# Performance work log

Hardware: AMD Instinct MI355X
Metric: run time of the kernel (lower is better)

The kernel has to match this reference:

```python
import math
import jax, jax.numpy as jnp
from jax import lax
import numpy as np

D_MODEL = 1024
BATCH = 8
SEQ = 8192
DEPTH = 2

CTX_LEN = 256
GRID_W = 64
EPS = 1e-6
ROPE_BASE = 10000.0
Q_BLOCK = 128
f32 = jnp.float32

H_A = 4
DH_A = 64
DV_A = 2 * DH_A
A_W = H_A * DV_A
H_B = 4
DH_B = 128
B_W = H_B * DH_B
GDN_CHUNK = 64
CONV_K = 5
H_C = 8
DH_C = 128
WIN_R = 8
WIN_C = 16
MIX_ODD = H_C * DH_C

MIX_EVEN = A_W + B_W
EVEN_IN = 3 * A_W + 4 * B_W + 4 * H_B
EVEN_CUTS = [A_W, 2 * A_W, 3 * A_W, 3 * A_W + 3 * B_W, 3 * A_W + 4 * B_W]
FF_HIDDEN = ((8 * D_MODEL // 3 + 255) // 256) * 256
N_EVEN = (DEPTH + 1) // 2
N_ODD = DEPTH // 2


def rms_norm(x, gain):
    xf = x.astype(f32)
    y = xf * lax.rsqrt(jnp.mean(xf * xf, axis=-1, keepdims=True) + EPS)
    return (y * gain.astype(f32)).astype(x.dtype)


def l2_norm(x):
    return x * lax.rsqrt(jnp.sum(x * x, axis=-1, keepdims=True) + EPS)


def heads(t, n):
    b, l, _ = t.shape
    return t.reshape(b, l, n, -1).transpose(0, 2, 1, 3)


def merge_heads(t):
    b, h, l, d = t.shape
    return t.transpose(0, 2, 1, 3).reshape(b, l, h * d)


def axial_rope(l, dim):
    n_freq = dim // 4
    inv = ROPE_BASE ** (-jnp.arange(n_freq, dtype=f32) / n_freq)
    t = jnp.arange(l)
    row = (t // GRID_W).astype(f32)
    col = (t % GRID_W).astype(f32)
    ang = jnp.concatenate([row[:, None] * inv, col[:, None] * inv], axis=-1)
    return jnp.cos(ang), jnp.sin(ang)


def apply_rope(x, cos, sin):
    xf = x.astype(f32).reshape(*x.shape[:-1], x.shape[-1] // 2, 2)
    x0, x1 = xf[..., 0], xf[..., 1]
    out = jnp.stack([x0 * cos - x1 * sin, x0 * sin + x1 * cos], axis=-1)
    return out.reshape(x.shape).astype(x.dtype)


def softmax_attention(q, k, v):
    s = jnp.einsum('bhqd,bhkd->bhqk', q, k).astype(f32) * (q.shape[-1] ** -0.5)
    return jnp.einsum('bhqk,bhkd->bhqd', jax.nn.softmax(s, axis=-1).astype(v.dtype), v)


def over_query_blocks(fn, qs):
    b, h, l, _ = qs[0].shape
    nb = l // Q_BLOCK
    blocked = tuple(jnp.moveaxis(t.reshape(b, h, nb, Q_BLOCK, t.shape[-1]), 2, 0) for t in qs)
    out = lax.map(lambda qq: fn(*qq), blocked)
    return jnp.moveaxis(out, 0, 2).reshape(b, h, l, out.shape[-1])


def diff_core(q1, q2, k1, k2, v, lam):
    scale = DH_A ** -0.5
    p1 = jax.nn.softmax(jnp.einsum('bhqd,bhkd->bhqk', q1, k1).astype(f32) * scale, axis=-1)
    p2 = jax.nn.softmax(jnp.einsum('bhqd,bhkd->bhqk', q2, k2).astype(f32) * scale, axis=-1)
    return jnp.einsum('bhqk,bhkd->bhqd', (p1 - lam * p2).astype(v.dtype), v)


def diff_attention(q, k, v, qc, kc, vc, qk_gain, lam_vec, subln, lam_init, cos, sin, ctx_out):
    lv = lam_vec.astype(f32)
    lam = jnp.exp(jnp.sum(lv[0] * lv[1])) - jnp.exp(jnp.sum(lv[2] * lv[3])) + lam_init

    def split_maps(t, gain, rope):
        t = heads(t, H_A)
        b, h, l, _ = t.shape
        t = rms_norm(t.reshape(b, h, l, 2, DH_A), gain)
        t1, t2 = t[..., 0, :], t[..., 1, :]
        if rope:
            t1, t2 = apply_rope(t1, cos, sin), apply_rope(t2, cos, sin)
        return t1, t2

    q1, q2 = split_maps(q, qk_gain[0], True)
    k1, k2 = split_maps(k, qk_gain[1], True)
    k1c, k2c = split_maps(kc, qk_gain[1], False)
    vh, vch = heads(v, H_A), heads(vc, H_A)
    k1a = jnp.concatenate([k1c, k1], axis=2)
    k2a = jnp.concatenate([k2c, k2], axis=2)
    va = jnp.concatenate([vch, vh], axis=2)
    o = over_query_blocks(lambda a, b_: diff_core(a, b_, k1a, k2a, va, lam), (q1, q2))

    def post(t):
        return merge_heads(rms_norm(t, subln) * (1.0 - lam_init))

    oc = None
    if ctx_out:
        q1c, q2c = split_maps(qc, qk_gain[0], False)
        oc = post(diff_core(q1c, q2c, k1c, k2c, vch, lam))
    return post(o), oc


def short_conv(t, w):
    c = t.shape[-1]
    y = lax.conv_general_dilated(t, w[:, None, :].astype(t.dtype), window_strides=(1,),
                                 padding=[(CONV_K // 2, CONV_K // 2)],
                                 dimension_numbers=('NWC', 'WIO', 'NWC'), feature_group_count=c)
    return jax.nn.silu(y)


def gdn_inputs(qkv, gates, conv_w, a_log, dt_bias):
    y = short_conv(qkv, conv_w).astype(f32)
    q, k, v = jnp.split(y, 3, axis=-1)
    q = l2_norm(heads(q, H_B)) * (DH_B ** -0.5)
    k = l2_norm(heads(k, H_B))
    v = heads(v, H_B)
    b, l, _ = gates.shape
    g = gates.astype(f32).transpose(0, 2, 1)
    beta = jax.nn.sigmoid(g[:, :2 * H_B]).reshape(b, 2, H_B, l)
    a = g[:, 2 * H_B:].reshape(b, 2, H_B, l)
    log_alpha = -jnp.exp(a_log.astype(f32))[None, :, :, None] * jax.nn.softplus(a + dt_bias.astype(f32)[None, :, :, None])
    return q, k, v, log_alpha, beta


def gated_delta_chunked(q, k, v, log_a, beta, s0):
    b, h, l, dk = q.shape
    dv = v.shape[-1]
    n = l // GDN_CHUNK
    rs = lambda t: t.reshape(b, h, n, GDN_CHUNK, *t.shape[3:])
    q, k, v, log_a, beta = rs(q), rs(k), rs(v), rs(log_a), rs(beta)
    g = jnp.cumsum(log_a, axis=-1)
    idx = jnp.arange(GDN_CHUNK)
    causal = idx[:, None] >= idx[None, :]
    strict = idx[:, None] > idx[None, :]
    decay = jnp.exp(jnp.where(causal, g[..., :, None] - g[..., None, :], -jnp.inf))
    kk = jnp.einsum('bhncd,bhnsd->bhncs', k, k)
    lmat = jnp.where(strict, beta[..., :, None] * decay * kk, 0.0)
    rhs = jnp.concatenate([beta[..., None] * v, (beta * jnp.exp(g))[..., None] * k], axis=-1)
    sol = lax.linalg.triangular_solve(jnp.eye(GDN_CHUNK, dtype=f32) + lmat, rhs,
                                      left_side=True, lower=True, unit_diagonal=True)
    u0, w = sol[..., :dv], sol[..., dv:]
    aqk = jnp.einsum('bhncd,bhnsd->bhncs', q, k) * decay
    qg = q * jnp.exp(g)[..., None]
    kg = k * jnp.exp(g[..., -1:] - g)[..., None]
    gl = jnp.exp(g[..., -1])

    def step(s, inp):
        u0_c, w_c, aqk_c, qg_c, kg_c, gl_c = inp
        u = u0_c - w_c @ s
        o = qg_c @ s + aqk_c @ u
        s = gl_c[..., None, None] * s + jnp.swapaxes(kg_c, -1, -2) @ u
        return s, o

    xs = tuple(jnp.moveaxis(t, 2, 0) for t in (u0, w, aqk, qg, kg, gl))
    s_fin, o = lax.scan(step, s0, xs)
    return jnp.moveaxis(o, 0, 2).reshape(b, h, l, dv), s_fin


def bidirectional_delta(lat, ctx):
    q, k, v, la, be = lat
    qc, kc, vc, lac, bec = ctx
    s0 = jnp.zeros((q.shape[0], H_B, DH_B, DH_B), f32)
    fl = lambda t: jnp.flip(t, axis=2)
    oc_f, s_f = gated_delta_chunked(qc, kc, vc, lac[:, 0], bec[:, 0], s0)
    oc_b, s_b = gated_delta_chunked(fl(qc), fl(kc), fl(vc), fl(lac[:, 1]), fl(bec[:, 1]), s0)
    o_f, _ = gated_delta_chunked(q, k, v, la[:, 0], be[:, 0], s_f)
    o_b, _ = gated_delta_chunked(fl(q), fl(k), fl(v), fl(la[:, 1]), fl(be[:, 1]), s_b)
    return o_f + fl(o_b), oc_f + fl(oc_b)


def gated_deltanet(qkv, gate, gates, qkv_c, gate_c, gates_c, conv_w, a_log, dt_bias, gain, ctx_out):
    lat = gdn_inputs(qkv, gates, conv_w, a_log, dt_bias)
    ctxi = gdn_inputs(qkv_c, gates_c, conv_w, a_log, dt_bias)
    o_lat, o_ctx = bidirectional_delta(lat, ctxi)

    def post(o, gg):
        b, l, _ = gg.shape
        o = rms_norm(o.transpose(0, 2, 1, 3), gain) * jax.nn.silu(gg.astype(f32).reshape(b, l, H_B, DH_B))
        return o.reshape(b, l, B_W).astype(gg.dtype)

    return post(o_lat, gate), (post(o_ctx, gate_c) if ctx_out else None)


def even_mixer(h, hc, w_in, w_out, qk_gain, lam_vec, subln, lam_init, conv_w, a_log, dt_bias,
               gdn_gain, cos, sin, ctx_out):
    qa, ka, va, qkv_b, g_b, gates_b = jnp.split(h @ w_in, EVEN_CUTS, axis=-1)
    qac, kac, vac, qkv_bc, g_bc, gates_bc = jnp.split(hc @ w_in, EVEN_CUTS, axis=-1)
    a_lat, a_ctx = diff_attention(qa, ka, va, qac, kac, vac, qk_gain, lam_vec, subln, lam_init,
                                  cos, sin, ctx_out)
    b_lat, b_ctx = gated_deltanet(qkv_b, g_b, gates_b, qkv_bc, g_bc, gates_bc, conv_w, a_log,
                                  dt_bias, gdn_gain, ctx_out)
    out = jnp.concatenate([a_lat, b_lat], axis=-1) @ w_out
    out_c = jnp.concatenate([a_ctx, b_ctx], axis=-1) @ w_out if ctx_out else None
    return out, out_c


def neighbourhood_attention(q, k, v, k_ctx, v_ctx, rpb):
    b, h, l, d = q.shape
    rows = l // GRID_W
    wr = min(WIN_R, rows)
    scale = d ** -0.5
    grid = lambda t: t.reshape(b, h, rows, GRID_W, d)
    qg, kg, vg = grid(q), grid(k), grid(v)
    cols = np.arange(GRID_W)
    c_start = np.clip(cols - WIN_C // 2, 0, GRID_W - WIN_C)
    col_mask = (cols[None, :] >= c_start[:, None]) & (cols[None, :] < c_start[:, None] + WIN_C)
    dc_idx = np.clip(cols[None, :] - cols[:, None] + WIN_C - 1, 0, 2 * WIN_C - 2)
    rpb_c = rpb[:, :, dc_idx]

    def row_block(r):
        r_start = jnp.clip(r - wr // 2, 0, rows - wr)
        q_r = lax.dynamic_index_in_dim(qg, r, axis=2, keepdims=False)
        k_b = lax.dynamic_slice_in_dim(kg, r_start, wr, axis=2)
        v_b = lax.dynamic_slice_in_dim(vg, r_start, wr, axis=2)
        dr_idx = r_start + jnp.arange(wr) - r + WIN_R - 1
        bias = jnp.take(rpb_c, dr_idx, axis=1).transpose(0, 2, 1, 3)
        s_lat = jnp.einsum('bhqd,bhrkd->bhqrk', q_r, k_b).astype(f32) * scale + bias.astype(f32)
        s_lat = jnp.where(col_mask[:, None, :], s_lat, -jnp.inf).reshape(b, h, GRID_W, wr * GRID_W)
        s_ctx = jnp.einsum('bhqd,bhkd->bhqk', q_r, k_ctx).astype(f32) * scale
        p = jax.nn.softmax(jnp.concatenate([s_lat, s_ctx], axis=-1), axis=-1).astype(v.dtype)
        p_lat = p[..., :wr * GRID_W].reshape(b, h, GRID_W, wr, GRID_W)
        return (jnp.einsum('bhqrk,bhrkd->bhqd', p_lat, v_b)
                + jnp.einsum('bhqk,bhkd->bhqd', p[..., wr * GRID_W:], v_ctx))

    out = lax.map(row_block, jnp.arange(rows))
    return jnp.moveaxis(out, 0, 2).reshape(b, h, l, d)


def odd_mixer(h, hc, w_in, w_out, qk_gain, rpb, ctx_out):
    q, k, v = jnp.split(h @ w_in, 3, axis=-1)
    kc, vc = jnp.split(hc @ w_in[:, MIX_ODD:], 2, axis=-1)
    q, k, v = rms_norm(heads(q, H_C), qk_gain[0]), rms_norm(heads(k, H_C), qk_gain[1]), heads(v, H_C)
    kc, vc = rms_norm(heads(kc, H_C), qk_gain[1]), heads(vc, H_C)
    out = merge_heads(neighbourhood_attention(q, k, v, kc, vc, rpb)) @ w_out
    out_c = None
    if ctx_out:
# ... rest of the reference not shown
```

## Files before the change

### kernel.hip

```cpp
#include <hip/hip_runtime.h>
#include <hip/hip_cooperative_groups.h>
#include <cstdio>
#include <cstdint>
namespace cg = cooperative_groups;

#define LAS __attribute__((address_space(3)))
typedef unsigned short bf16_t;
typedef short bf16x8 __attribute__((ext_vector_type(8)));
typedef short s16x4 __attribute__((ext_vector_type(4)));
typedef float f32x4 __attribute__((ext_vector_type(4)));
typedef float f32x16 __attribute__((ext_vector_type(16)));
typedef unsigned u32x4 __attribute__((ext_vector_type(4)));
typedef unsigned u32x2 __attribute__((ext_vector_type(2)));

#ifndef N_LAUNCH_MODE
#define N_LAUNCH_MODE 1
#endif

constexpr int DM = 1024, NLAT = 65536, NCTX = 2048, MTOT = NLAT + NCTX, SEQ = 8192, CTXL = 256, FF = 2816;
constexpr int EV_N = 3600, EV_NP = 3840, OD_N = 3072;
constexpr int NCHUNKP = 64 * 132;
constexpr int NTHREADS = 512;
constexpr int LDS_BYTES = 135168 + 16;

constexpr size_t al256(size_t x) { return (x + 255) / 256 * 256; }
constexpr size_t WS_W_EVIN = 0;
constexpr size_t WS_W_EVOUT = WS_W_EVIN + al256((size_t)EV_NP * DM * 2);
constexpr size_t WS_W_ODIN = WS_W_EVOUT + al256((size_t)DM * DM * 2);
constexpr size_t WS_W_ODOUT = WS_W_ODIN + al256((size_t)OD_N * DM * 2);
constexpr size_t WS_W_FFIN = WS_W_ODOUT + al256((size_t)DM * DM * 2);
constexpr size_t WS_W_FFOUT = WS_W_FFIN + al256((size_t)2 * 2 * FF * DM * 2);
constexpr size_t WS_MOD = WS_W_FFOUT + al256((size_t)2 * DM * FF * 2);
constexpr size_t WS_H = WS_MOD + al256((size_t)2 * 9 * 6144 * 4);
constexpr size_t WS_PROJ = WS_H + al256((size_t)MTOT * DM * 2);
constexpr size_t WS_MIX = WS_PROJ + al256((size_t)MTOT * EV_NP * 2);
constexpr size_t WS_T = WS_MIX + al256((size_t)MTOT * DM * 2);
constexpr size_t WS_AQK = WS_T + al256((size_t)NCHUNKP * 4096 * 2);
constexpr size_t WS_GV = WS_AQK + al256((size_t)NCHUNKP * 4096 * 2);
constexpr size_t WS_BV = WS_GV + al256((size_t)NCHUNKP * 64 * 4);
constexpr size_t WS_GATES = WS_BV + al256((size_t)NCHUNKP * 64 * 4);
constexpr size_t WS_CTXRES = WS_GATES + al256((size_t)MTOT * 16 * 4);
constexpr size_t WS_BAR = WS_CTXRES + al256((size_t)NCTX * DM * 4);
constexpr size_t WS_END = WS_BAR + 16384;

struct Params {
    const float *x, *c, *ctx, *c_ctx, *ada_w, *ada_b, *norm_mix, *norm_ffn, *ffn_w_in, *ffn_w_out, *even_w_in, *even_w_out,
        *diff_qk_gain, *diff_lambda, *diff_subln, *gdn_conv, *gdn_a_log, *gdn_dt_bias, *gdn_norm, *odd_w_in, *odd_w_out, *na_qk_gain, *na_rpb;
    float* out; unsigned char* ws; int ph_lo, ph_hi;
};

__device__ __forceinline__ float bf2f(bf16_t b) { return __uint_as_float(((unsigned)b) << 16); }
__device__ __forceinline__ bf16_t f2bf(float f) { unsigned u = __float_as_uint(f); u += 0x7FFFu + ((u >> 16) & 1u); return (bf16_t)(u >> 16); }
__device__ __forceinline__ unsigned cvtpk(float lo, float hi) { unsigned r; asm volatile("v_cvt_pk_bf16_f32 %0, %1, %2" : "=v"(r) : "v"(lo), "v"(hi)); return r; }
__device__ __forceinline__ float siluf(float v) { return v / (1.f + __expf(-v)); }
__device__ __forceinline__ void unpack8(bf16x8 v, float* f) {
#pragma unroll
    for (int i = 0; i < 8; ++i) f[i] = bf2f((bf16_t)v[i]);
}
__device__ __forceinline__ bf16x8 pack8(const float* f) {
    u32x4 w = {cvtpk(f[0], f[1]), cvtpk(f[2], f[3]), cvtpk(f[4], f[5]), cvtpk(f[6], f[7])};
    return *reinterpret_cast<bf16x8*>(&w);
}

namespace pg8 {
constexpr int BM = 256, BK = 64, HALF = 128, HTB = HALF * BK * 2, STAGE_BYTES = 8 * HTB, NXCD = 8, WGM = 8;
__host__ __device__ __forceinline__ int lds_byte(int r, int c) { const int st = (r >> 4) * 2 + (c >> 5), rr = r & 15, cc = c & 31, ob = rr * 64 + cc * 2; return st * 1024 + (ob ^ (((ob >> 9) & 1) << 5)); }
__host__ __device__ __forceinline__ void stage_rc(int b, int& R, int& C) { const int st = b / 1024, sb = b % 1024, swz = sb ^ (((sb >> 9) & 1) << 5); R = (st >> 1) * 16 + swz / 64; C = (st & 1) * 32 + (swz % 64) / 2; }
__host__ __device__ __forceinline__ int perm32(int rho) { const int n = rho >> 4, i = rho & 15; return 8 * (i >> 2) + 4 * n + (i & 3); }
struct Unit { int pm, pn; };
struct Gemm { const bf16_t* A; const bf16_t* Bt; int M, N, K; };
struct StaticOrder {
    int nM, nN, nwg, G, c;
    __device__ void init(int M, int N, int G_, int c_) { nM = M / BM; nN = N / BM; nwg = nM * nN; G = G_; c = c_; }
// ... 331 lines not shown
                const float s = rsqrtf(ss + 1e-6f) * (i == 0 ? 0.08838834764831845f : 1.f);
#pragma unroll
                for (int e = 0; e < 8; ++e) y[e] *= s; }
            *(bf16x8*)(qkvp + (size_t)row * 1536 + c0) = pack8(y);
        }
        if (lane < 16) { const float gv = bf2f(P[3584 + lane]); float o;
            if (lane < 8) o = 1.f / (1.f + expf(-gv));
            else { const float z = gv + p.gdn_dt_bias[lane - 8]; const float sp = z > 20.f ? z : log1pf(expf(z)); o = -expf(p.gdn_a_log[lane - 8]) * sp; }
            gbuf[(size_t)row * 16 + lane] = o; }
    }
}

__device__ __forceinline__ int gdn_row(int b, int pc, int tau, int dir) {
    const int tt = dir ? 63 - tau : tau;
    return pc < 4 ? NLAT + b * CTXL + pc * 64 + tt : b * SEQ + (pc - 4) * 64 + tt;
}
__device__ __forceinline__ void gdn_pre_phase(const Params& p, unsigned char* lds) {
    const int lane = threadIdx.x & 63, wid = threadIdx.x >> 6;
    float* Lw = (float*)(lds + wid * 16896);
    float* gs = Lw + 4096; float* bs = gs + 64;
    const bf16_t* qkvp = (const bf16_t*)p.out;
    const float* gbuf = (const float*)(p.ws + WS_GATES);
    bf16_t* Tb = (bf16_t*)(p.ws + WS_T); bf16_t* Ab = (bf16_t*)(p.ws + WS_AQK);
    float* gv = (float*)(p.ws + WS_GV); float* bv = (float*)(p.ws + WS_BV);
    const int lane0 = lane;
    for (int cp = blockIdx.x * 8 + wid; cp < NCHUNKP; cp += gridDim.x * 8) {
        int lane = lane0; asm volatile("" : "+v"(lane));
        const int r32 = lane & 31, hi = lane >> 5;
        const int pc = cp % 132, ch = cp / 132, dir = ch & 1, h = (ch >> 1) & 3, b = ch >> 3;
        { const int R = gdn_row(b, pc, lane, dir);
          float g = gbuf[(size_t)R * 16 + 8 + dir * 4 + h]; const float be = gbuf[(size_t)R * 16 + dir * 4 + h];
#pragma unroll
          for (int o = 1; o < 64; o <<= 1) { const float t = __shfl_up(g, o); if (lane >= o) g += t; }
          gs[lane] = g; bs[lane] = be; gv[(size_t)cp * 64 + lane] = g; bv[(size_t)cp * 64 + lane] = be; }
        bf16x8 kf[2][8];
#pragma unroll
        for (int mi = 0; mi < 2; ++mi) { const size_t R = (size_t)gdn_row(b, pc, 32 * mi + r32, dir);
#pragma unroll
            for (int d0 = 0; d0 < 8; ++d0) kf[mi][d0] = *(const bf16x8*)(qkvp + R * 1536 + 512 + h * 128 + d0 * 16 + hi * 8); }
        bf16_t* Ao = Ab + (size_t)cp * 4096;
#pragma unroll
        for (int mi = 0; mi < 2; ++mi) {
            bf16x8 qf[8];
            { const size_t R = (size_t)gdn_row(b, pc, 32 * mi + r32, dir);
#pragma unroll
              for (int d0 = 0; d0 < 8; ++d0) qf[d0] = *(const bf16x8*)(qkvp + R * 1536 + h * 128 + d0 * 16 + hi * 8); }
#pragma unroll
            for (int ni = 0; ni <= mi; ++ni) {
                f32x16 ckk = {}, cqk = {};
#pragma unroll
                for (int d0 = 0; d0 < 8; ++d0) { ckk = __builtin_amdgcn_mfma_f32_32x32x16_bf16(kf[mi][d0], kf[ni][d0], ckk, 0, 0, 0);
                                                 cqk = __builtin_amdgcn_mfma_f32_32x32x16_bf16(qf[d0], kf[ni][d0], cqk, 0, 0, 0); }
                const int sg = 32 * ni + r32; const float gsg = gs[sg];
#pragma unroll
                for (int r = 0; r < 16; ++r) { const int tau = 32 * mi + crow(r, hi);
                    const float dec = tau >= sg ? expf(gs[tau] - gsg) : 0.f;
                    Lw[tau * 64 + sg] = tau > sg ? bs[tau] * dec * ckk[r] : 0.f;
                    Ao[tau * 64 + sg] = f2bf(cqk[r] * dec); }
                asm volatile("" ::: "memory");
            }
        }
#pragma unroll
        for (int r = 0; r < 16; ++r) Ao[crow(r, hi) * 64 + 32 + r32] = 0;
        float Tc[64];
#pragma unroll
        for (int i = 0; i < 64; ++i) { float a = (i == lane) ? 1.f : 0.f;
#pragma unroll
            for (int j = 0; j < i; ++j) a -= Lw[i * 64 + j] * Tc[j];
            Tc[i] = a; asm volatile("" ::: "memory"); }
        bf16_t* To = Tb + (size_t)cp * 4096;
#pragma unroll
        for (int i = 0; i < 64; ++i) To[i * 64 + lane] = f2bf(Tc[i]);
    }
}

constexpr int G_KA = 0, G_KV = 16384, G_QA = 32768, G_TT = 49152, G_AQ = G_TT + 9216, G_RT = G_AQ + 9216, G_UT = G_RT + 4608, G_UP = G_UT + 4608,
              G_ST = G_UP + 4608, G_ST2 = G_ST + 8704, G_VS = G_ST2 + 8704, G_GS = G_VS + 4096, G_BS = G_GS + 256, G_END = G_BS + 256;
__device__ __forceinline__ void gdn_scan_phase(const Params& p, unsigned char* lds) {
    const int tid = threadIdx.x, lane = tid & 63, wid = tid >> 6, r32 = lane & 31, hi = lane >> 5;
    const bf16_t* qkvp = (const bf16_t*)p.out;
    const bf16_t* Tb = (const bf16_t*)(p.ws + WS_T); const bf16_t* Ab = (const bf16_t*)(p.ws + WS_AQK);
    const float* gv = (const float*)(p.ws + WS_GV); const float* bv = (const float*)(p.ws + WS_BV);
    bf16_t* obuf = (bf16_t*)(p.ws + WS_H);
    const float* gsl = (const float*)(lds + G_GS); const float* bsl = (const float*)(lds + G_BS);
    const int sr = tid >> 4, sc = (tid & 15) * 8;
    const int vb0 = (int)(uintptr_t)(lds + G_KV) + v_rd_base(lane);
    for (int wi = blockIdx.x; wi < 256; wi += gridDim.x) {
        const int chain = wi >> 2, cs = wi & 3, b = chain >> 3, h = (chain >> 1) & 3, dir = chain & 1;
        f32x16 Sacc = {};
        for (int i = tid; i < 2 * 8704 / 4; i += NTHREADS) ((unsigned*)(lds + G_ST))[i] = 0u;
        bf16x8 sk0, sk1, sq0, sq1, sT, sA, sV; float sg = 0.f;
#define GLOAD(step) do { const int pc_ = dir == 0 ? (step) : ((step) < 4 ? 3 - (step) : 4 + 127 - ((step) - 4)); \
        const size_t cp_ = (size_t)chain * 132 + pc_; \
        const size_t R0_ = (size_t)gdn_row(b, pc_, sr, dir), R1_ = (size_t)gdn_row(b, pc_, 32 + sr, dir); \
        sk0 = *(const bf16x8*)(qkvp + R0_ * 1536 + 512 + h * 128 + sc); sk1 = *(const bf16x8*)(qkvp + R1_ * 1536 + 512 + h * 128 + sc); \
        sq0 = *(const bf16x8*)(qkvp + R0_ * 1536 + h * 128 + sc); sq1 = *(const bf16x8*)(qkvp + R1_ * 1536 + h * 128 + sc); \
        sT = *(const bf16x8*)(Tb + cp_ * 4096 + tid * 8); sA = *(const bf16x8*)(Ab + cp_ * 4096 + tid * 8); \
        if (tid < 256) { const size_t Rv_ = (size_t)gdn_row(b, pc_, tid >> 2, dir); sV = *(const bf16x8*)(qkvp + Rv_ * 1536 + 1024 + h * 128 + cs * 32 + (tid & 3) * 8); } \
        if (tid < 64) sg = gv[cp_ * 64 + tid]; else if (tid < 128) sg = bv[cp_ * 64 + tid - 64]; } while (0)
#define GWRITE() do { *(bf16x8*)(lds + G_KA + KSWZ(sr, sc * 2)) = sk0; *(bf16x8*)(lds + G_KA + KSWZ(32 + sr, sc * 2)) = sk1; \
        *(bf16x8*)(lds + G_KV + v_st(sr, sc)) = sk0; *(bf16x8*)(lds + G_KV + v_st(32 + sr, sc)) = sk1; \
        *(bf16x8*)(lds + G_QA + KSWZ(sr, sc * 2)) = sq0; *(bf16x8*)(lds + G_QA + KSWZ(32 + sr, sc * 2)) = sq1; \
        *(bf16x8*)(lds + G_TT + (tid >> 3) * 144 + (tid & 7) * 16) = sT; *(bf16x8*)(lds + G_AQ + (tid >> 3) * 144 + (tid & 7) * 16) = sA; \
        if (tid < 256) *(bf16x8*)(lds + G_VS + (tid >> 2) * 64 + (tid & 3) * 16) = sV; \
        if (tid < 64) ((float*)(lds + G_GS))[tid] = sg; else if (tid < 128) ((float*)(lds + G_BS))[tid - 64] = sg; } while (0)
        GLOAD(0);
        for (int step = 0; step < 132; ++step) {
            GWRITE();
            __syncthreads();
            if (step + 1 < 132) GLOAD(step + 1);
            const int pc = dir == 0 ? step : (step < 4 ? 3 - step : 4 + 127 - (step - 4));
            f32x16 acc = {};
            const int mi = wid & 1;
            if (wid < 4) {
                const unsigned char* At = lds + (wid < 2 ? G_KA : G_QA);
#pragma unroll
                for (int d0 = 0; d0 < 8; ++d0) {
                    const bf16x8 a = *(const bf16x8*)(At + KSWZ(32 * mi + r32, (d0 * 16 + hi * 8) * 2));
                    const bf16x8 bb = *(const bf16x8*)(lds + G_ST + r32 * 272 + (d0 * 16 + hi * 8) * 2);
                    const bf16x8 bl = *(const bf16x8*)(lds + G_ST2 + r32 * 272 + (d0 * 16 + hi * 8) * 2);
                    acc = __builtin_amdgcn_mfma_f32_32x32x16_bf16(a, bb, acc, 0, 0, 0);
                    acc = __builtin_amdgcn_mfma_f32_32x32x16_bf16(a, bl, acc, 0, 0, 0); }
                if (wid < 2) {
#pragma unroll
                    for (int g4 = 0; g4 < 4; ++g4) { float rv[4];
#pragma unroll
                        for (int j = 0; j < 4; ++j) { const int tau = 32 * mi + 8 * g4 + 4 * hi + j;
                            const float vv = bf2f(*(const bf16_t*)(lds + G_VS + tau * 64 + r32 * 2));
                            rv[j] = bsl[tau] * (vv - expf(gsl[tau]) * acc[g4 * 4 + j]); }
                        u32x2 w; w.x = cvtpk(rv[0], rv[1]); w.y = cvtpk(rv[2], rv[3]);
                        *(u32x2*)(lds + G_RT + r32 * 144 + (32 * mi + 8 * g4 + 4 * hi) * 2) = w; }
                } else {
#pragma unroll
                    for (int r = 0; r < 16; ++r) acc[r] *= expf(gsl[32 * mi + crow(r, hi)]);
                }
            }
            __syncthreads();
            if (wid < 2) {
                f32x16 u = {};
#pragma unroll
                for (int s = 0; s < 4; ++s) {
                    const bf16x8 a = *(const bf16x8*)(lds + G_TT + (32 * mi + r32) * 144 + (16 * s + hi * 8) * 2);
                    const bf16x8 bb = *(const bf16x8*)(lds + G_RT + r32 * 144 + (16 * s + hi * 8) * 2);
                    u = __builtin_amdgcn_mfma_f32_32x32x16_bf16(a, bb, u, 0, 0, 0); }
                const float glast = gsl[63];
#pragma unroll
                for (int g4 = 0; g4 < 4; ++g4) { float uv[4], up[4];
#pragma unroll
                    for (int j = 0; j < 4; ++j) { const int tau = 32 * mi + 8 * g4 + 4 * hi + j; uv[j] = u[g4 * 4 + j]; up[j] = uv[j] * expf(glast - gsl[tau]); }
                    u32x2 w; w.x = cvtpk(uv[0], uv[1]); w.y = cvtpk(uv[2], uv[3]);
                    *(u32x2*)(lds + G_UT + r32 * 144 + (32 * mi + 8 * g4 + 4 * hi) * 2) = w;
                    u32x2 w2; w2.x = cvtpk(up[0], up[1]); w2.y = cvtpk(up[2], up[3]);
                    *(u32x2*)(lds + G_UP + r32 * 144 + (32 * mi + 8 * g4 + 4 * hi) * 2) = w2; }
            }
            __syncthreads();
            if (wid == 2 || wid == 3) {
#pragma unroll
                for (int s = 0; s < 4; ++s) {
                    const bf16x8 a = *(const bf16x8*)(lds + G_AQ + (32 * mi + r32) * 144 + (16 * s + hi * 8) * 2);
                    const bf16x8 bb = *(const bf16x8*)(lds + G_UT + r32 * 144 + (16 * s + hi * 8) * 2);
                    acc = __builtin_amdgcn_mfma_f32_32x32x16_bf16(a, bb, acc, 0, 0, 0); }
#pragma unroll
                for (int r = 0; r < 16; ++r) { const size_t R = (size_t)gdn_row(b, pc, 32 * mi + crow(r, hi), dir);
                    obuf[((size_t)dir * MTOT + R) * 512 + h * 128 + cs * 32 + r32] = f2bf(acc[r]); }
            } else if (wid >= 4) {
                const float gl = expf(gsl[63]);
#pragma unroll
                for (int r = 0; r < 16; ++r) Sacc[r] *= gl;
                const bf16x8 pa0 = *(const bf16x8*)(lds + G_UP + r32 * 144 + (0 + hi * 8) * 2), pa1 = *(const bf16x8*)(lds + G_UP + r32 * 144 + (16 + hi * 8) * 2),
                             pa2 = *(const bf16x8*)(lds + G_UP + r32 * 144 + (32 + hi * 8) * 2), pa3 = *(const bf16x8*)(lds + G_UP + r32 * 144 + (48 + hi * 8) * 2);
                const int d0 = wid - 4;
                if (d0 == 0) pv_one<0>(Sacc, vb0, pa0, pa1, pa2, pa3); else if (d0 == 1) pv_one<1>(Sacc, vb0, pa0, pa1, pa2, pa3);
                else if (d0 == 2) pv_one<2>(Sacc, vb0, pa0, pa1, pa2, pa3); else pv_one<3>(Sacc, vb0, pa0, pa1, pa2, pa3);
#pragma unroll
                for (int r = 0; r < 16; ++r) { const bf16_t sh = f2bf(Sacc[r]);
                    *(bf16_t*)(lds + G_ST + crow(r, hi) * 272 + (32 * d0 + r32) * 2) = sh;
                    *(bf16_t*)(lds + G_ST2 + crow(r, hi) * 272 + (32 * d0 + r32) * 2) = f2bf(Sacc[r] - bf2f(sh)); }
            }
            __syncthreads();
        }
#undef GLOAD
#undef GWRITE
    }
}

__device__ __forceinline__ void gdn_post_phase(const Params& p) {
    const int lane = threadIdx.x & 63, wid = threadIdx.x >> 6;
    const bf16_t* obuf = (const bf16_t*)(p.ws + WS_H);
    const bf16_t* proj = (const bf16_t*)(p.ws + WS_PROJ);
    bf16_t* mix = (bf16_t*)(p.ws + WS_MIX);
    const int d = (lane & 15) * 8;
    for (int row = blockIdx.x * 8 + wid; row < MTOT; row += gridDim.x * 8) {
        float a[8], bb[8], g[8], y[8];
        unpack8(*(const bf16x8*)(obuf + (size_t)row * 512 + lane * 8), a);
        unpack8(*(const bf16x8*)(obuf + ((size_t)MTOT + row) * 512 + lane * 8), bb);
        unpack8(*(const bf16x8*)(proj + (size_t)row * EV_NP + 3072 + lane * 8), g);
        float ss = 0.f;
#pragma unroll
        for (int i = 0; i < 8; ++i) { a[i] += bb[i]; ss += a[i] * a[i]; }
        ss += __shfl_xor(ss, 1); ss += __shfl_xor(ss, 2); ss += __shfl_xor(ss, 4); ss += __shfl_xor(ss, 8);
        const float rstd = rsqrtf(ss * (1.f / 128.f) + 1e-6f);
#pragma unroll
        for (int i = 0; i < 8; ++i) y[i] = a[i] * rstd * p.gdn_norm[d + i] * (g[i] / (1.f + expf(-g[i])));
        *(bf16x8*)(mix + (size_t)row * DM + 512 + lane * 8) = pack8(y);
    }
}

__device__ __forceinline__ void diffattn_phase(const Params& p, unsigned char* lds) {
    const int tid = threadIdx.x, wid = tid >> 6, lane = tid & 63, r32 = lane & 31, hi = lane >> 5;
    const bf16_t* proj = (const bf16_t*)(p.ws + WS_PROJ);
    bf16_t* mix = (bf16_t*)(p.ws + WS_MIX);
    float s01 = 0.f, s23 = 0.f;
    for (int i = 0; i < 64; ++i) { s01 += p.diff_lambda[i] * p.diff_lambda[64 + i]; s23 += p.diff_lambda[128 + i] * p.diff_lambda[192 + i]; }
    const float lam = expf(s01) - expf(s23) + 0.2f;
    float* X = (float*)lds; float* li = (float*)(lds + 131072) + wid * 64;
    const int sr = tid >> 4, sc = (tid & 15) * 8, vst0 = v_st(sr, sc), vst1 = v_st(32 + sr, sc);
    const int ksw0 = KSWZ(sr, sc * 2), ksw1 = KSWZ(32 + sr, sc * 2);
    const int vbase = (int)(uintptr_t)lds + v_rd_base(lane);
    const int map = wid >> 2, wq = wid & 3;
    unsigned char* Qs = lds + 98304 + wid * 4096 + lane * 16;
    for (int it = blockIdx.x; it < 2112; it += gridDim.x) {
        int b, h, NT, qrow0;
        if (it < 2048) { b = it >> 8; h = (it >> 6) & 3; const int qb = it & 63; NT = 132; qrow0 = b * SEQ + qb * 128; }
        else { const int j = it - 2048; b = j >> 3; h = (j >> 1) & 3; NT = 4; qrow0 = NLAT + b * CTXL + (j & 1) * 128; }
        { const bf16_t* qp = proj + (size_t)(qrow0 + 32 * wq + r32) * EV_NP + h * 128 + map * 64 + hi * 8;
#pragma unroll
          for (int d0 = 0; d0 < 4; ++d0) *(bf16x8*)(Qs + d0 * 1024) = *(const bf16x8*)(qp + d0 * 16); }
        f32x16 o[4] = {}; float lsum = 0.f;
        bf16x8 vs0, vs1, ks0, ks1;
#define DLOAD(j) do { const size_t R0_ = (size_t)((j) < 4 ? NLAT + b * CTXL + 64 * (j) : b * SEQ + 64 * ((j) - 4)) + sr; \
        const bf16_t* pp_ = proj + R0_ * EV_NP + h * 128 + sc; \
        vs0 = *(const bf16x8*)(pp_ + 1024); vs1 = *(const bf16x8*)(pp_ + 1024 + (size_t)32 * EV_NP); \
        ks0 = *(const bf16x8*)(pp_ + 512); ks1 = *(const bf16x8*)(pp_ + 512 + (size_t)32 * EV_NP); } while (0)
#define DWRITE(bo) do { *(bf16x8*)(lds + (bo) + vst0) = vs0; *(bf16x8*)(lds + (bo) + vst1) = vs1; \
        *(bf16x8*)(lds + (bo) + 16384 + ksw0) = ks0; *(bf16x8*)(lds + (bo) + 16384 + ksw1) = ks1; } while (0)
#define DQK(P0, P1, bo) do { P0 = (f32x16){}; P1 = (f32x16){}; const unsigned char* Ks_ = lds + (bo) + 16384; \
        _Pragma("unroll") for (int d0 = 0; d0 < 4; ++d0) { const int cb_ = (map * 64 + d0 * 16 + hi * 8) * 2; \
            const bf16x8 b0_ = *(const bf16x8*)(Ks_ + KSWZ(r32, cb_)), b1_ = *(const bf16x8*)(Ks_ + KSWZ(32 + r32, cb_)); \
            const bf16x8 qd_ = *(const bf16x8*)(Qs + d0 * 1024); \
            P0 = __builtin_amdgcn_mfma_f32_32x32x16_bf16(b0_, qd_, P0, 0, 0, 0); \
            P1 = __builtin_amdgcn_mfma_f32_32x32x16_bf16(b1_, qd_, P1, 0, 0, 0); } } while (0)
#define DSM(P0, P1) do { _Pragma("unroll") for (int r = 0; r < 16; ++r) { P0[r] = __builtin_amdgcn_exp2f(P0[r]); P1[r] = __builtin_amdgcn_exp2f(P1[r]); lsum += P0[r] + P1[r]; } \
        PK4(P0, 0, pa0); PK4(P0, 8, pa1); PK4(P1, 0, pa2); PK4(P1, 8, pa3); } while (0)
#define DSTEP(N0, N1, O0, O1, j) do { if ((j) + 1 < NT) DLOAD((j) + 1); \
        DQK(N0, N1, bcur); DSM(O0, O1); pv_d0(o, vbase + bprev, pa0, pa1, pa2, pa3); \
        if ((j) + 1 < NT) DWRITE(bnext); __syncthreads(); \
        { const int t_ = bprev; bprev = bcur; bcur = bnext; bnext = t_; } } while (0)
        f32x16 pA0, pA1, pB0, pB1; bf16x8 pa0, pa1, pa2, pa3;
        DLOAD(0); DWRITE(0); DLOAD(1); DWRITE(32768); __syncthreads();
        DQK(pA0, pA1, 0);
        int bprev = 0, bcur = 32768, bnext = 65536;
        for (int j = 1; j + 1 < NT; j += 2) { DSTEP(pB0, pB1, pA0, pA1, j); DSTEP(pA0, pA1, pB0, pB1, j + 1); }
        DSTEP(pB0, pB1, pA0, pA1, NT - 1);
        DSM(pB0, pB1); pv_d0(o, vbase + bprev, pa0, pa1, pa2, pa3);
        __syncthreads();
#undef DLOAD
#undef DWRITE
#undef DQK
#undef DSM
#undef DSTEP
        const float lt = halfswap_add(lsum);
        if (hi == 0) li[r32] = lt;
        asm volatile("s_waitcnt lgkmcnt(0)" ::: "memory");
        float rli[16];
#pragma unroll
        for (int r = 0; r < 16; ++r) rli[r] = 1.f / li[crow(r, hi)];
        if (map == 1) {
#pragma unroll
            for (int d0 = 0; d0 < 4; ++d0)
#pragma unroll
                for (int r = 0; r < 16; ++r) X[(wq * 64 + d0 * 16 + r) * 64 + lane] = o[d0][r] * rli[r] * lam;
        }
        __syncthreads();
        if (map == 0) {
#pragma unroll
            for (int d0 = 0; d0 < 4; ++d0)
#pragma unroll
                for (int r = 0; r < 16; ++r) o[d0][r] = o[d0][r] * rli[r] - X[(wq * 64 + d0 * 16 + r) * 64 + lane];
#pragma unroll
            for (int r = 0; r < 16; ++r) {
                float ss = o[0][r] * o[0][r] + o[1][r] * o[1][r] + o[2][r] * o[2][r] + o[3][r] * o[3][r];
                ss += __shfl_xor(ss, 1); ss += __shfl_xor(ss, 2); ss += __shfl_xor(ss, 4); ss += __shfl_xor(ss, 8); ss += __shfl_xor(ss, 16);
                const float rstd = rsqrtf(ss * (1.f / 128.f) + 1e-6f) * 0.8f;
                bf16_t* mp = mix + (size_t)(qrow0 + 32 * wq + crow(r, hi)) * DM + h * 128 + r32;
#pragma unroll
                for (int d0 = 0; d0 < 4; ++d0) mp[32 * d0] = f2bf(o[d0][r] * rstd * p.diff_subln[32 * d0 + r32]);
            }
        }
        __syncthreads();
    }
// ... 163 lines not shown
__global__ void __launch_bounds__(NTHREADS, 2) fwd_megakernel(Params p) {
    extern __shared__ __attribute__((aligned(16))) unsigned char lds[];
    cg::grid_group grid = cg::this_grid();
    LAS unsigned char* ldsl = (LAS unsigned char*)lds;
    const int lo = p.ph_lo, hi = p.ph_hi;
#ifdef ONLY_PH
#define IN(k) (((ONLY_PH >> (k)) & 1) && lo <= (k) && (k) < hi)
#else
#define IN(k) (lo <= (k) && (k) < hi)
#endif
#define SEAM(k) do { if (IN(k) && IN((k) + 1)) { if ((k) == 0) grid.sync(); else { XcdBarrier xb_; xb_.bar = (unsigned*)(p.ws + WS_BAR); xb_.x = xb_xcc_id(); xb_.st = (volatile LAS unsigned*)(ldsl + 135168); xcd_barrier(xb_); } } } while (0)
    unsigned char* ws = p.ws;
    const bf16_t* H = (const bf16_t*)(ws + WS_H);
    bf16_t* PROJ = (bf16_t*)(ws + WS_PROJ);
    const bf16_t* MIX = (const bf16_t*)(ws + WS_MIX);
    float* CTXRES = (float*)(ws + WS_CTXRES);
    const float* MOD = (const float*)(ws + WS_MOD);
    const int G = gridDim.x, c = blockIdx.x;
    if (threadIdx.x < 4) ((volatile LAS unsigned*)(ldsl + 135168))[threadIdx.x] = 0u;
    __syncthreads();
    (void)xcd_barrier_post((unsigned*)(ws + WS_BAR), (volatile LAS unsigned*)(ldsl + 135168));

    if (IN(0)) REP(0) { ada_phase(p, lds); wconv_phase(p, lds); }
    SEAM(0);
    if (IN(1)) REP(1) norm_phase(p, p.x, p.ctx, 0, 0, MTOT);
    SEAM(1);
    if (IN(2)) REP(2) { pg8::Gemm g{H, (const bf16_t*)(ws + WS_W_EVIN), MTOT, EV_NP, DM}; pg8::StaticOrder S; S.init(MTOT, EV_NP, G, c);
        pg8::EpiBf16 E{PROJ, EV_NP}; pg8::gemm_phase(ldsl, g, S, E); }
    SEAM(2);
    if (IN(3)) prep0_phase(p);
    SEAM(3);
    if (IN(4)) REP(4) gdn_pre_phase(p, lds);
    SEAM(4);
    if (IN(5)) { REP(20) { gdn_scan_phase(p, lds); __syncthreads(); } REP(5) { diffattn_phase(p, lds); __syncthreads(); } }
    SEAM(5);
    if (IN(6)) REP(6) gdn_post_phase(p);
    SEAM(6);
    if (IN(7)) REP(7) { pg8::Gemm g{MIX, (const bf16_t*)(ws + WS_W_EVOUT), MTOT, DM, DM}; pg8::StaticOrder S; S.init(MTOT, DM, G, c);
        pg8::EpiResid E{p.x, p.ctx, p.out, CTXRES, MOD, 2048}; pg8::gemm_phase(ldsl, g, S, E); }
    SEAM(7);
    if (IN(8)) norm_phase(p, p.out, CTXRES, 0, 1, MTOT);
    SEAM(8);
    if (IN(9)) REP(9) { pg8::Gemm g{H, (const bf16_t*)(ws + WS_W_FFIN), MTOT, 2 * FF, DM}; pg8::StaticOrder S; S.init(MTOT, 2 * FF, G, c);
        pg8::EpiSwiglu E{PROJ, FF}; pg8::gemm_phase(ldsl, g, S, E); }
    SEAM(9);
    if (IN(10)) { pg8::Gemm g{PROJ, (const bf16_t*)(ws + WS_W_FFOUT), MTOT, DM, FF}; pg8::StaticOrder S; S.init(MTOT, DM, G, c);
        pg8::EpiResid E{p.out, CTXRES, p.out, CTXRES, MOD, 5120}; pg8::gemm_phase(ldsl, g, S, E); }
    SEAM(10);
    if (IN(11)) norm_phase(p, p.out, CTXRES, 1, 0, MTOT);
    SEAM(11);
    if (IN(12)) { pg8::Gemm g{H, (const bf16_t*)(ws + WS_W_ODIN), MTOT, OD_N, DM}; pg8::StaticOrder S; S.init(MTOT, OD_N, G, c);
        pg8::EpiBf16 E{PROJ, OD_N}; pg8::gemm_phase(ldsl, g, S, E); }
    SEAM(12);
    if (IN(13)) { natten_phase(p, lds); if ((PROBE_REP >> 13) & 1) { __syncthreads(); natten_phase(p, lds); } }
    SEAM(13);
    if (IN(14)) { pg8::Gemm g{MIX, (const bf16_t*)(ws + WS_W_ODOUT), NLAT, DM, DM}; pg8::StaticOrder S; S.init(NLAT, DM, G, c);
        pg8::EpiResid E{p.out, CTXRES, p.out, CTXRES, MOD + 9 * 6144, 2048}; pg8::gemm_phase(ldsl, g, S, E); }
    SEAM(14);
    if (IN(15)) norm_phase(p, p.out, CTXRES, 1, 1, NLAT);
    SEAM(15);
    if (IN(16)) { pg8::Gemm g{H, (const bf16_t*)(ws + WS_W_FFIN) + (size_t)2 * FF * DM, NLAT, 2 * FF, DM}; pg8::StaticOrder S; S.init(NLAT, 2 * FF, G, c);
        pg8::EpiSwiglu E{PROJ, FF}; pg8::gemm_phase(ldsl, g, S, E); }
    SEAM(16);
    if (IN(17)) { pg8::Gemm g{PROJ, (const bf16_t*)(ws + WS_W_FFOUT) + (size_t)DM * FF, NLAT, DM, FF}; pg8::StaticOrder S; S.init(NLAT, DM, G, c);
        pg8::EpiResid E{p.out, CTXRES, p.out, CTXRES, MOD + 9 * 6144, 5120}; pg8::gemm_phase(ldsl, g, S, E); }
#undef IN
#undef SEAM
// ... 30 lines not shown
```

Before: 8.062 ms.

## Drop split-bf16 state, precompute gate exps, DMA attention tiles straight to LDS

The GDN scan stops storing the chunk state as a hi/lo bf16 pair and does one MFMA pass instead of two. It also reuses the V-layout K tile instead of a separate swizzled K copy. Gate exponentials exp(g) and exp(g_last-g) are now computed once in the pre phase and stored in workspace, which removes per-step expf calls. MFMA accumulation is split into two independent chains. Separately, differential attention loads K/V tiles with global_load_lds direct-to-LDS DMA instead of register staging. The risk is reduced precision in the recurrent state.

```diff
diff --git a/kernel.hip b/kernel.hip
--- a/kernel.hip
+++ b/kernel.hip
@@ -38,7 +38,8 @@
 constexpr size_t WS_AQK = WS_T + al256((size_t)NCHUNKP * 4096 * 2);
 constexpr size_t WS_GV = WS_AQK + al256((size_t)NCHUNKP * 4096 * 2);
 constexpr size_t WS_BV = WS_GV + al256((size_t)NCHUNKP * 64 * 4);
-constexpr size_t WS_GATES = WS_BV + al256((size_t)NCHUNKP * 64 * 4);
+constexpr size_t WS_EL = WS_BV + al256((size_t)NCHUNKP * 64 * 4);
+constexpr size_t WS_GATES = WS_EL + al256((size_t)NCHUNKP * 64 * 4);
 constexpr size_t WS_CTXRES = WS_GATES + al256((size_t)MTOT * 16 * 4);
 constexpr size_t WS_BAR = WS_CTXRES + al256((size_t)NCTX * DM * 4);
 constexpr size_t WS_END = WS_BAR + 16384;
@@ -436,7 +437,7 @@
           float g = gbuf[(size_t)R * 16 + 8 + dir * 4 + h]; const float be = gbuf[(size_t)R * 16 + dir * 4 + h];
 #pragma unroll
           for (int o = 1; o < 64; o <<= 1) { const float t = __shfl_up(g, o); if (lane >= o) g += t; }
-          gs[lane] = g; bs[lane] = be; gv[(size_t)cp * 64 + lane] = g; bv[(size_t)cp * 64 + lane] = be; }
+          gs[lane] = g; bs[lane] = be; const float gl_ = __shfl(g, 63); gv[(size_t)cp * 64 + lane] = expf(g); bv[(size_t)cp * 64 + lane] = be; ((float*)(p.ws + WS_EL))[(size_t)cp * 64 + lane] = expf(gl_ - g); }
         bf16x8 kf[2][8];
 #pragma unroll
         for (int mi = 0; mi < 2; ++mi) { const size_t R = (size_t)gdn_row(b, pc, 32 * mi + r32, dir);
@@ -478,21 +479,20 @@
     }
 }
 
-constexpr int G_KA = 0, G_KV = 16384, G_QA = 32768, G_TT = 49152, G_AQ = G_TT + 9216, G_RT = G_AQ + 9216, G_UT = G_RT + 4608, G_UP = G_UT + 4608,
-              G_ST = G_UP + 4608, G_ST2 = G_ST + 8704, G_VS = G_ST2 + 8704, G_GS = G_VS + 4096, G_BS = G_GS + 256, G_END = G_BS + 256;
+constexpr int G_KV = 0, G_QA = 16384, G_TT = 32768, G_AQ = G_TT + 9216, G_RT = G_AQ + 9216, G_UT = G_RT + 4608, G_UP = G_UT + 4608,
+              G_ST = G_UP + 4608, G_VS = G_ST + 8704, G_GS = G_VS + 4096, G_BS = G_GS + 256, G_EL = G_BS + 256, G_END = G_EL + 256;
 __device__ __forceinline__ void gdn_scan_phase(const Params& p, unsigned char* lds) {
-    const int tid = threadIdx.x, lane = tid & 63, wid = tid >> 6, r32 = lane & 31, hi = lane >> 5;
+    const int tid = threadIdx.x, lane0 = tid & 63, wid = tid >> 6;
     const bf16_t* qkvp = (const bf16_t*)p.out;
     const bf16_t* Tb = (const bf16_t*)(p.ws + WS_T); const bf16_t* Ab = (const bf16_t*)(p.ws + WS_AQK);
     const float* gv = (const float*)(p.ws + WS_GV); const float* bv = (const float*)(p.ws + WS_BV);
     bf16_t* obuf = (bf16_t*)(p.ws + WS_H);
-    const float* gsl = (const float*)(lds + G_GS); const float* bsl = (const float*)(lds + G_BS);
+    const float* gsl = (const float*)(lds + G_GS); const float* bsl = (const float*)(lds + G_BS); const float* esl = (const float*)(lds + G_EL);
     const int sr = tid >> 4, sc = (tid & 15) * 8;
-    const int vb0 = (int)(uintptr_t)(lds + G_KV) + v_rd_base(lane);
     for (int wi = blockIdx.x; wi < 256; wi += gridDim.x) {
         const int chain = wi >> 2, cs = wi & 3, b = chain >> 3, h = (chain >> 1) & 3, dir = chain & 1;
         f32x16 Sacc = {};
-        for (int i = tid; i < 2 * 8704 / 4; i += NTHREADS) ((unsigned*)(lds + G_ST))[i] = 0u;
+        for (int i = tid; i < 8704 / 4; i += NTHREADS) ((unsigned*)(lds + G_ST))[i] = 0u;
         bf16x8 sk0, sk1, sq0, sq1, sT, sA, sV; float sg = 0.f;
 #define GLOAD(step) do { const int pc_ = dir == 0 ? (step) : ((step) < 4 ? 3 - (step) : 4 + 127 - ((step) - 4)); \
         const size_t cp_ = (size_t)chain * 132 + pc_; \
@@ -501,57 +501,71 @@
         sq0 = *(const bf16x8*)(qkvp + R0_ * 1536 + h * 128 + sc); sq1 = *(const bf16x8*)(qkvp + R1_ * 1536 + h * 128 + sc); \
         sT = *(const bf16x8*)(Tb + cp_ * 4096 + tid * 8); sA = *(const bf16x8*)(Ab + cp_ * 4096 + tid * 8); \
         if (tid < 256) { const size_t Rv_ = (size_t)gdn_row(b, pc_, tid >> 2, dir); sV = *(const bf16x8*)(qkvp + Rv_ * 1536 + 1024 + h * 128 + cs * 32 + (tid & 3) * 8); } \
-        if (tid < 64) sg = gv[cp_ * 64 + tid]; else if (tid < 128) sg = bv[cp_ * 64 + tid - 64]; } while (0)
-#define GWRITE() do { *(bf16x8*)(lds + G_KA + KSWZ(sr, sc * 2)) = sk0; *(bf16x8*)(lds + G_KA + KSWZ(32 + sr, sc * 2)) = sk1; \
-        *(bf16x8*)(lds + G_KV + v_st(sr, sc)) = sk0; *(bf16x8*)(lds + G_KV + v_st(32 + sr, sc)) = sk1; \
+        if (tid < 64) sg = gv[cp_ * 64 + tid]; else if (tid < 128) sg = bv[cp_ * 64 + tid - 64]; else if (tid < 192) sg = ((const float*)(p.ws + WS_EL))[cp_ * 64 + tid - 128]; } while (0)
+#define GWRITE() do { *(bf16x8*)(lds + G_KV + v_st(sr, sc)) = sk0; *(bf16x8*)(lds + G_KV + v_st(32 + sr, sc)) = sk1; \
         *(bf16x8*)(lds + G_QA + KSWZ(sr, sc * 2)) = sq0; *(bf16x8*)(lds + G_QA + KSWZ(32 + sr, sc * 2)) = sq1; \
         *(bf16x8*)(lds + G_TT + (tid >> 3) * 144 + (tid & 7) * 16) = sT; *(bf16x8*)(lds + G_AQ + (tid >> 3) * 144 + (tid & 7) * 16) = sA; \
         if (tid < 256) *(bf16x8*)(lds + G_VS + (tid >> 2) * 64 + (tid & 3) * 16) = sV; \
-        if (tid < 64) ((float*)(lds + G_GS))[tid] = sg; else if (tid < 128) ((float*)(lds + G_BS))[tid - 64] = sg; } while (0)
+        if (tid < 192) ((float*)(lds + G_GS))[tid] = sg; } while (0)
         GLOAD(0);
         for (int step = 0; step < 132; ++step) {
             GWRITE();
             __syncthreads();
             if (step + 1 < 132) GLOAD(step + 1);
+            int lane = lane0; asm volatile("" : "+v"(lane));
+            const int r32 = lane & 31, hi = lane >> 5;
+            const int vb0 = (int)(uintptr_t)(lds + G_KV) + v_rd_base(lane);
             const int pc = dir == 0 ? step : (step < 4 ? 3 - step : 4 + 127 - (step - 4));
             f32x16 acc = {};
             const int mi = wid & 1;
             if (wid < 4) {
-                const unsigned char* At = lds + (wid < 2 ? G_KA : G_QA);
-#pragma unroll
-                for (int d0 = 0; d0 < 8; ++d0) {
-                    const bf16x8 a = *(const bf16x8*)(At + KSWZ(32 * mi + r32, (d0 * 16 + hi * 8) * 2));
-                    const bf16x8 bb = *(const bf16x8*)(lds + G_ST + r32 * 272 + (d0 * 16 + hi * 8) * 2);
-                    const bf16x8 bl = *(const bf16x8*)(lds + G_ST2 + r32 * 272 + (d0 * 16 + hi * 8) * 2);
-                    acc = __builtin_amdgcn_mfma_f32_32x32x16_bf16(a, bb, acc, 0, 0, 0);
-                    acc = __builtin_amdgcn_mfma_f32_32x32x16_bf16(a, bl, acc, 0, 0, 0); }
+                f32x16 acc2 = {};
+                if (wid < 2) {
+#pragma unroll
+                    for (int d0 = 0; d0 < 8; d0 += 2) {
+                        const bf16x8 a0 = *(const bf16x8*)(lds + G_KV + v_st(32 * mi + r32, d0 * 16 + hi * 8)), a1 = *(const bf16x8*)(lds + G_KV + v_st(32 * mi + r32, d0 * 16 + 16 + hi * 8));
+                        const bf16x8 b0 = *(const bf16x8*)(lds + G_ST + r32 * 272 + (d0 * 16 + hi * 8) * 2), b1 = *(const bf16x8*)(lds + G_ST + r32 * 272 + (d0 * 16 + 16 + hi * 8) * 2);
+                        acc = __builtin_amdgcn_mfma_f32_32x32x16_bf16(a0, b0, acc, 0, 0, 0);
+                        acc2 = __builtin_amdgcn_mfma_f32_32x32x16_bf16(a1, b1, acc2, 0, 0, 0); }
+                } else {
+#pragma unroll
+                    for (int d0 = 0; d0 < 8; d0 += 2) {
+                        const bf16x8 a0 = *(const bf16x8*)(lds + G_QA + KSWZ(32 * mi + r32, (d0 * 16 + hi * 8) * 2)), a1 = *(const bf16x8*)(lds + G_QA + KSWZ(32 * mi + r32, (d0 * 16 + 16 + hi * 8) * 2));
+                        const bf16x8 b0 = *(const bf16x8*)(lds + G_ST + r32 * 272 + (d0 * 16 + hi * 8) * 2), b1 = *(const bf16x8*)(lds + G_ST + r32 * 272 + (d0 * 16 + 16 + hi * 8) * 2);
+                        acc = __builtin_amdgcn_mfma_f32_32x32x16_bf16(a0, b0, acc, 0, 0, 0);
+                        acc2 = __builtin_amdgcn_mfma_f32_32x32x16_bf16(a1, b1, acc2, 0, 0, 0); }
+                }
+#pragma unroll
+                for (int r = 0; r < 16; ++r) acc[r] += acc2[r];
                 if (wid < 2) {
 #pragma unroll
                     for (int g4 = 0; g4 < 4; ++g4) { float rv[4];
 #pragma unroll
                         for (int j = 0; j < 4; ++j) { const int tau = 32 * mi + 8 * g4 + 4 * hi + j;
                             const float vv = bf2f(*(const bf16_t*)(lds + G_VS + tau * 64 + r32 * 2));
-                            rv[j] = bsl[tau] * (vv - expf(gsl[tau]) * acc[g4 * 4 + j]); }
+                            rv[j] = bsl[tau] * (vv - gsl[tau] * acc[g4 * 4 + j]); }
                         u32x2 w; w.x = cvtpk(rv[0], rv[1]); w.y = cvtpk(rv[2], rv[3]);
                         *(u32x2*)(lds + G_RT + r32 * 144 + (32 * mi + 8 * g4 + 4 * hi) * 2) = w; }
                 } else {
 #pragma unroll
-                    for (int r = 0; r < 16; ++r) acc[r] *= expf(gsl[32 * mi + crow(r, hi)]);
+                    for (int r = 0; r < 16; ++r) acc[r] *= gsl[32 * mi + crow(r, hi)];
                 }
             }
             __syncthreads();
             if (wid < 2) {
-                f32x16 u = {};
-#pragma unroll
-                for (int s = 0; s < 4; ++s) {
-                    const bf16x8 a = *(const bf16x8*)(lds + G_TT + (32 * mi + r32) * 144 + (16 * s + hi * 8) * 2);
-                    const bf16x8 bb = *(const bf16x8*)(lds + G_RT + r32 * 144 + (16 * s + hi * 8) * 2);
-                    u = __builtin_amdgcn_mfma_f32_32x32x16_bf16(a, bb, u, 0, 0, 0); }
-                const float glast = gsl[63];
+                f32x16 u = {}, u2 = {};
+#pragma unroll
+                for (int s = 0; s < 4; s += 2) {
+                    const bf16x8 a0 = *(const bf16x8*)(lds + G_TT + (32 * mi + r32) * 144 + (16 * s + hi * 8) * 2), a1 = *(const bf16x8*)(lds + G_TT + (32 * mi + r32) * 144 + (16 * s + 16 + hi * 8) * 2);
+                    const bf16x8 b0 = *(const bf16x8*)(lds + G_RT + r32 * 144 + (16 * s + hi * 8) * 2), b1 = *(const bf16x8*)(lds + G_RT + r32 * 144 + (16 * s + 16 + hi * 8) * 2);
+                    u = __builtin_amdgcn_mfma_f32_32x32x16_bf16(a0, b0, u, 0, 0, 0);
+                    u2 = __builtin_amdgcn_mfma_f32_32x32x16_bf16(a1, b1, u2, 0, 0, 0); }
+#pragma unroll
+                for (int r = 0; r < 16; ++r) u[r] += u2[r];
 #pragma unroll
                 for (int g4 = 0; g4 < 4; ++g4) { float uv[4], up[4];
 #pragma unroll
-                    for (int j = 0; j < 4; ++j) { const int tau = 32 * mi + 8 * g4 + 4 * hi + j; uv[j] = u[g4 * 4 + j]; up[j] = uv[j] * expf(glast - gsl[tau]); }
+                    for (int j = 0; j < 4; ++j) { const int tau = 32 * mi + 8 * g4 + 4 * hi + j; uv[j] = u[g4 * 4 + j]; up[j] = uv[j] * esl[tau]; }
                     u32x2 w; w.x = cvtpk(uv[0], uv[1]); w.y = cvtpk(uv[2], uv[3]);
                     *(u32x2*)(lds + G_UT + r32 * 144 + (32 * mi + 8 * g4 + 4 * hi) * 2) = w;
                     u32x2 w2; w2.x = cvtpk(up[0], up[1]); w2.y = cvtpk(up[2], up[3]);
@@ -568,7 +582,7 @@
                 for (int r = 0; r < 16; ++r) { const size_t R = (size_t)gdn_row(b, pc, 32 * mi + crow(r, hi), dir);
                     obuf[((size_t)dir * MTOT + R) * 512 + h * 128 + cs * 32 + r32] = f2bf(acc[r]); }
             } else if (wid >= 4) {
-                const float gl = expf(gsl[63]);
+                const float gl = gsl[63];
 #pragma unroll
                 for (int r = 0; r < 16; ++r) Sacc[r] *= gl;
                 const bf16x8 pa0 = *(const bf16x8*)(lds + G_UP + r32 * 144 + (0 + hi * 8) * 2), pa1 = *(const bf16x8*)(lds + G_UP + r32 * 144 + (16 + hi * 8) * 2),
@@ -577,9 +591,7 @@
                 if (d0 == 0) pv_one<0>(Sacc, vb0, pa0, pa1, pa2, pa3); else if (d0 == 1) pv_one<1>(Sacc, vb0, pa0, pa1, pa2, pa3);
                 else if (d0 == 2) pv_one<2>(Sacc, vb0, pa0, pa1, pa2, pa3); else pv_one<3>(Sacc, vb0, pa0, pa1, pa2, pa3);
 #pragma unroll
-                for (int r = 0; r < 16; ++r) { const bf16_t sh = f2bf(Sacc[r]);
-                    *(bf16_t*)(lds + G_ST + crow(r, hi) * 272 + (32 * d0 + r32) * 2) = sh;
-                    *(bf16_t*)(lds + G_ST2 + crow(r, hi) * 272 + (32 * d0 + r32) * 2) = f2bf(Sacc[r] - bf2f(sh)); }
+                for (int r = 0; r < 16; ++r) *(bf16_t*)(lds + G_ST + crow(r, hi) * 272 + (32 * d0 + r32) * 2) = f2bf(Sacc[r]);
             }
             __syncthreads();
         }
@@ -618,8 +630,15 @@
     for (int i = 0; i < 64; ++i) { s01 += p.diff_lambda[i] * p.diff_lambda[64 + i]; s23 += p.diff_lambda[128 + i] * p.diff_lambda[192 + i]; }
     const float lam = expf(s01) - expf(s23) + 0.2f;
     float* X = (float*)lds; float* li = (float*)(lds + 131072) + wid * 64;
-    const int sr = tid >> 4, sc = (tid & 15) * 8, vst0 = v_st(sr, sc), vst1 = v_st(32 + sr, sc);
-    const int ksw0 = KSWZ(sr, sc * 2), ksw1 = KSWZ(32 + sr, sc * 2);
+    LAS unsigned char* ldsl = (LAS unsigned char*)lds;
+    int koff[2], voff[2];
+#pragma unroll
+    for (int i = 0; i < 2; ++i) {
+        const int g = i * 512 + tid;
+        { const int row = g >> 4, cg = (g & 15) ^ (row & 7); koff[i] = row * EV_NP + cg * 8; }
+        { const int o = g * 16, st = o >> 9, w = o & 511, kk = (st >> 2) * 8 + (w >> 6);
+          const int k = (kk & ~0xC) | ((kk & 4) << 1) | ((kk & 8) >> 1), cc = (st & 3) * 32 + ((w & 63) >> 4) * 8; voff[i] = k * EV_NP + cc; }
+    }
     const int vbase = (int)(uintptr_t)lds + v_rd_base(lane);
     const int map = wid >> 2, wq = wid & 3;
     unsigned char* Qs = lds + 98304 + wid * 4096 + lane * 16;
@@ -631,13 +650,10 @@
 #pragma unroll
           for (int d0 = 0; d0 < 4; ++d0) *(bf16x8*)(Qs + d0 * 1024) = *(const bf16x8*)(qp + d0 * 16); }
         f32x16 o[4] = {}; float lsum = 0.f;
-        bf16x8 vs0, vs1, ks0, ks1;
-#define DLOAD(j) do { const size_t R0_ = (size_t)((j) < 4 ? NLAT + b * CTXL + 64 * (j) : b * SEQ + 64 * ((j) - 4)) + sr; \
-        const bf16_t* pp_ = proj + R0_ * EV_NP + h * 128 + sc; \
-        vs0 = *(const bf16x8*)(pp_ + 1024); vs1 = *(const bf16x8*)(pp_ + 1024 + (size_t)32 * EV_NP); \
-        ks0 = *(const bf16x8*)(pp_ + 512); ks1 = *(const bf16x8*)(pp_ + 512 + (size_t)32 * EV_NP); } while (0)
-#define DWRITE(bo) do { *(bf16x8*)(lds + (bo) + vst0) = vs0; *(bf16x8*)(lds + (bo) + vst1) = vs1; \
-        *(bf16x8*)(lds + (bo) + 16384 + ksw0) = ks0; *(bf16x8*)(lds + (bo) + 16384 + ksw1) = ks1; } while (0)
+#define DDMA(j, bo) do { const bf16_t* pp_ = proj + (size_t)((j) < 4 ? NLAT + b * CTXL + 64 * (j) : b * SEQ + 64 * ((j) - 4)) * EV_NP + h * 128; \
+        _Pragma("unroll") for (int i_ = 0; i_ < 2; ++i_) { \
+            __builtin_amdgcn_global_load_lds((const unsigned*)(pp_ + 1024 + voff[i_]), (LAS unsigned*)(ldsl + (bo) + i_ * 8192 + wid * 1024), 16, 0, 0); \
+            __builtin_amdgcn_global_load_lds((const unsigned*)(pp_ + 512 + koff[i_]), (LAS unsigned*)(ldsl + (bo) + 16384 + i_ * 8192 + wid * 1024), 16, 0, 0); } } while (0)
 #define DQK(P0, P1, bo) do { P0 = (f32x16){}; P1 = (f32x16){}; const unsigned char* Ks_ = lds + (bo) + 16384; \
         _Pragma("unroll") for (int d0 = 0; d0 < 4; ++d0) { const int cb_ = (map * 64 + d0 * 16 + hi * 8) * 2; \
             const bf16x8 b0_ = *(const bf16x8*)(Ks_ + KSWZ(r32, cb_)), b1_ = *(const bf16x8*)(Ks_ + KSWZ(32 + r32, cb_)); \
@@ -646,20 +662,19 @@
             P1 = __builtin_amdgcn_mfma_f32_32x32x16_bf16(b1_, qd_, P1, 0, 0, 0); } } while (0)
 #define DSM(P0, P1) do { _Pragma("unroll") for (int r = 0; r < 16; ++r) { P0[r] = __builtin_amdgcn_exp2f(P0[r]); P1[r] = __builtin_amdgcn_exp2f(P1[r]); lsum += P0[r] + P1[r]; } \
         PK4(P0, 0, pa0); PK4(P0, 8, pa1); PK4(P1, 0, pa2); PK4(P1, 8, pa3); } while (0)
-#define DSTEP(N0, N1, O0, O1, j) do { if ((j) + 1 < NT) DLOAD((j) + 1); \
+#define DSTEP(N0, N1, O0, O1, j) do { if ((j) + 1 < NT) DDMA((j) + 1, bnext); \
         DQK(N0, N1, bcur); DSM(O0, O1); pv_d0(o, vbase + bprev, pa0, pa1, pa2, pa3); \
-        if ((j) + 1 < NT) DWRITE(bnext); __syncthreads(); \
+        asm volatile("s_waitcnt vmcnt(0)" ::: "memory"); __syncthreads(); \
         { const int t_ = bprev; bprev = bcur; bcur = bnext; bnext = t_; } } while (0)
         f32x16 pA0, pA1, pB0, pB1; bf16x8 pa0, pa1, pa2, pa3;
-        DLOAD(0); DWRITE(0); DLOAD(1); DWRITE(32768); __syncthreads();
+        DDMA(0, 0); DDMA(1, 32768); asm volatile("s_waitcnt vmcnt(0)" ::: "memory"); __syncthreads();
         DQK(pA0, pA1, 0);
         int bprev = 0, bcur = 32768, bnext = 65536;
         for (int j = 1; j + 1 < NT; j += 2) { DSTEP(pB0, pB1, pA0, pA1, j); DSTEP(pA0, pA1, pB0, pB1, j + 1); }
         DSTEP(pB0, pB1, pA0, pA1, NT - 1);
         DSM(pB0, pB1); pv_d0(o, vbase + bprev, pa0, pa1, pa2, pa3);
         __syncthreads();
-#undef DLOAD
-#undef DWRITE
+#undef DDMA
 #undef DQK
 #undef DSM
 #undef DSTEP
@@ -889,7 +904,14 @@
     SEAM(3);
     if (IN(4)) REP(4) gdn_pre_phase(p, lds);
     SEAM(4);
-    if (IN(5)) { REP(20) { gdn_scan_phase(p, lds); __syncthreads(); } REP(5) { diffattn_phase(p, lds); __syncthreads(); } }
+    if (IN(5)) {
+#ifndef SKIP_SCAN
+        REP(20) { gdn_scan_phase(p, lds); __syncthreads(); }
+#endif
+#ifndef SKIP_DA
+        REP(5) { diffattn_phase(p, lds); __syncthreads(); }
+#endif
+    }
     SEAM(5);
     if (IN(6)) REP(6) gdn_post_phase(p);
     SEAM(6);
```

Result: faster. 7.889 ms (-2.1%).
